# Kernel optimization log

Measured on AMD Instinct MI355X. Metric: run time of the kernel, lower is better.

The kernel has to match this reference:

```python
"""One inference step of a 4-layer hybrid decoder trunk (RWKV-7 time mixing || chunked causal gMLP spatial gating).

Each layer: h -> RMSNorm -> ONE combined input projection whose columns are partitioned into
  RWKV-7 branch : r, k, v (D_R each), decay low-rank down (R_W), in-context-rate low-rank down (R_A)
                  [these columns pass through a learned width-2 token shift], SiLU gate (D_R)
  SGU branch    : u, v (D_G each), SiLU gate (D_G)
  merge gates   : gate_a, gate_b (D_MODEL each)
RWKV-7 branch: wkv7 per-token recurrence S_t = S_{t-1}(diag(w_t) - kk_t (kk_t*a_t)^T) + v_t k_t^T, y_t = S_t r_t,
  per-head group norm + bonus term, times SiLU gate, projected to D_MODEL.
SGU branch: u * (W_s LN(v) + b) with W_s a lower-triangular 128x128 position-mixing matrix per channel group
  applied inside 128-aligned chunks, times SiLU gate, projected to D_MODEL.
Merge: sigmoid(gate_a)*A + sigmoid(gate_b)*B, then one output projection, residual add. Final RMSNorm.

Inputs:
  x_prompt    (BATCH, SEQ, D_MODEL)      new sequences, positions 0..SEQ-1
  x_sample    (DEC_BATCH, DEC_SEQ, D_MODEL) new tokens at positions PAST_LEN..PAST_LEN+DEC_SEQ-1
  state_wkv   (DEPTH, DEC_BATCH, H_R, HEAD, HEAD)  RWKV-7 matrix state (value x key) per layer
  state_shift (DEPTH, DEC_BATCH, 1, D_SHIFT)       last pre-shift row of the token-shifted projection columns
  + weights (stacked over DEPTH).
Output tuple:
  y_prompt          (BATCH, SEQ, D_MODEL)
  y_sample          (DEC_BATCH, DEC_SEQ, D_MODEL)
  new_wkv_prompt    (DEPTH, BATCH, H_R, HEAD, HEAD)
  new_shift_prompt  (DEPTH, BATCH, 1, D_SHIFT)
  new_wkv_sample    (DEPTH, DEC_BATCH, H_R, HEAD, HEAD)
  new_shift_sample  (DEPTH, DEC_BATCH, 1, D_SHIFT)
  new_chunk_v_sample(DEPTH, DEC_BATCH, DEC_SEQ, D_G)  normalised SGU v rows of the new chunk
"""
import jax, jax.numpy as jnp
from jax import lax

D_MODEL = 2048
BATCH = 4
SEQ = 2048
DEPTH = 4
DEC_BATCH = 128
DEC_SEQ = 8

HEAD = 64
D_R = D_MODEL // 2
H_R = D_R // HEAD
R_W = 64
R_A = 64
D_SHIFT = 3 * D_R + R_W + R_A
CHUNK = 128
D_G = D_MODEL // 2
N_GROUPS = 8
GW = D_G // N_GROUPS
N_IN = D_SHIFT + D_R + 3 * D_G + 2 * D_MODEL
RMS_EPS = 1e-6
LN_EPS = 1e-5
GN_EPS = 64e-5


def rms_norm(x, g):
    xf = x.astype(jnp.float32)
    y = xf * lax.rsqrt(jnp.mean(xf * xf, axis=-1, keepdims=True) + RMS_EPS)
    return (y * g).astype(x.dtype)


def layer_norm(x, g, b):
    xf = x.astype(jnp.float32)
    mu = jnp.mean(xf, axis=-1, keepdims=True)
    var = jnp.mean(jnp.square(xf - mu), axis=-1, keepdims=True)
    return ((xf - mu) * lax.rsqrt(var + LN_EPS) * g + b).astype(x.dtype)


def wkv7_scan(S0, r, w, k, v, a, b):
    """Per-token RWKV-7 recurrence. r,w,k,v,a,b: (B,T,H,HEAD) f32; S0: (B,H,HEAD_v,HEAD_k)."""
    def step(S, inp):
        r_t, w_t, k_t, v_t, a_t, b_t = inp
        Sa = jnp.einsum('bhvk,bhk->bhv', S, a_t)
        S = S * w_t[:, :, None, :] + Sa[..., None] * b_t[:, :, None, :] + v_t[..., None] * k_t[:, :, None, :]
        y = jnp.einsum('bhvk,bhk->bhv', S, r_t)
        return S, y
    xs = tuple(jnp.swapaxes(t, 0, 1) for t in (r, w, k, v, a, b))
    S, ys = lax.scan(step, S0, xs)
    return S, jnp.swapaxes(ys, 0, 1)


def chunk_spatial_mix(vn, sgu_w, sgu_b):
    """Causal chunked position mixing. vn: (B,T,D_G); chunks of CHUNK start at multiples of CHUNK.
    T is either a multiple of CHUNK (prompt) or < CHUNK (first rows of a new chunk, sample)."""
    Bn, T, _ = vn.shape
    L = CHUNK if T % CHUNK == 0 else T
    C = T // L
    vr = vn.reshape(Bn, C, L, N_GROUPS, GW)
    mask = jnp.tril(jnp.ones((L, L), vn.dtype))
    Wm = sgu_w[:, :L, :L] * mask
    s = jnp.einsum('gts,bcsgd->bctgd', Wm, vr) + jnp.transpose(sgu_b[:, :L])[None, None, :, :, None]
    return s.reshape(Bn, T, D_G)


def mixer_layer(h, shift_prev, S0, norm_g, w_in, shift_mu, w0, w2, a0, a2, k_k, k_a, r_k,
                lnx_g, lnx_b, sgu_ln_g, sgu_ln_b, sgu_w, sgu_b, w_proj_a, w_proj_b, w_out):
    Bn, T, _ = h.shape
    xn = rms_norm(h, norm_g)
    z = xn @ w_in
    zs = z[..., :D_SHIFT]
    zs_prev = jnp.concatenate([shift_prev.astype(z.dtype), zs[:, :-1]], axis=1)
    zs_mix = zs + (zs_prev - zs) * shift_mu
    new_shift = zs[:, -1:]
    r, k, v, wd, ad = jnp.split(zs_mix, [D_R, 2 * D_R, 3 * D_R, 3 * D_R + R_W], axis=-1)
    g_r, u, vg, g_g, gate_a, gate_b = jnp.split(
        z[..., D_SHIFT:], [D_R, D_R + D_G, D_R + 2 * D_G, D_R + 3 * D_G, D_R + 3 * D_G + D_MODEL], axis=-1)

    f32 = jnp.float32
    r, k, v, wd, ad = (t.astype(f32) for t in (r, k, v, wd, ad))
    w_log = -jax.nn.softplus(-(w0 + jnp.tanh(wd) @ w2)) - 0.5
    decay = jnp.exp(-jnp.exp(w_log))
    a_gate = jax.nn.sigmoid(a0 + ad @ a2)
    kk = (k * k_k).reshape(Bn, T, H_R, HEAD)
    kk = kk / jnp.maximum(jnp.linalg.norm(kk, axis=-1, keepdims=True), 1e-12)
    k = k * (1.0 + (a_gate - 1.0) * k_a)
    hs = lambda t: t.reshape(Bn, T, H_R, HEAD)
    rh, kh, vh, ah = hs(r), hs(k), hs(v), hs(a_gate)
    S, y = wkv7_scan(S0.astype(f32), rh, hs(decay), kh, vh, -kk, kk * ah)
    mu = jnp.mean(y, axis=-1, keepdims=True)
    var = jnp.mean(jnp.square(y - mu), axis=-1, keepdims=True)
    y = (y - mu) * lax.rsqrt(var + GN_EPS) * lnx_g.reshape(H_R, HEAD) + lnx_b.reshape(H_R, HEAD)
    y = y + jnp.sum(rh * kh * r_k, axis=-1, keepdims=True) * vh
    y = y.reshape(Bn, T, D_R).astype(h.dtype)
    ya = (y * jax.nn.silu(g_r)) @ w_proj_a

    vn = layer_norm(vg, sgu_ln_g, sgu_ln_b)
    s = chunk_spatial_mix(vn, sgu_w, sgu_b)
    yb = (u * s * jax.nn.silu(g_g)) @ w_proj_b

    m = jax.nn.sigmoid(gate_a) * ya + jax.nn.sigmoid(gate_b) * yb
    return h + m @ w_out, new_shift, S, vn


def setup_inputs(seed: int = 0) -> dict:
    key = jax.random.key(seed)
    ks = jax.random.split(key, 32)
    nrm = lambda k, shape, s: jax.random.normal(k, shape, jnp.float32) * s
    return {
        "x_prompt": nrm(ks[0], (BATCH, SEQ, D_MODEL), 1.0),
        "x_sample": nrm(ks[1], (DEC_BATCH, DEC_SEQ, D_MODEL), 1.0),
        "state_wkv": nrm(ks[2], (DEPTH, DEC_BATCH, H_R, HEAD, HEAD), 0.3),
        "state_shift": nrm(ks[3], (DEPTH, DEC_BATCH, 1, D_SHIFT), 1.0),
        "norm_g": 1.0 + nrm(ks[4], (DEPTH, D_MODEL), 0.05),
        "w_in": nrm(ks[5], (DEPTH, D_MODEL, N_IN), D_MODEL ** -0.5),
        "shift_mu": jax.random.uniform(ks[6], (DEPTH, D_SHIFT), jnp.float32, 0.1, 0.9),
        "w0": nrm(ks[7], (DEPTH, D_R), 0.5),
        "w2": nrm(ks[8], (DEPTH, R_W, D_R), 0.5 * R_W ** -0.5),
        "a0": nrm(ks[9], (DEPTH, D_R), 0.1),
        "a2": nrm(ks[10], (DEPTH, R_A, D_R), R_A ** -0.5),
        "k_k": 0.85 + nrm(ks[11], (DEPTH, D_R), 0.05),
        "k_a": 1.0 + nrm(ks[12], (DEPTH, D_R), 0.05),
        "r_k": nrm(ks[13], (DEPTH, H_R, HEAD), 0.1),
        "lnx_g": 1.0 + nrm(ks[14], (DEPTH, D_R), 0.05),
        "lnx_b": nrm(ks[15], (DEPTH, D_R), 0.02),
        "sgu_ln_g": 1.0 + nrm(ks[16], (DEPTH, D_G), 0.05),
        "sgu_ln_b": nrm(ks[17], (DEPTH, D_G), 0.02),
        "sgu_w": nrm(ks[18], (DEPTH, N_GROUPS, CHUNK, CHUNK), CHUNK ** -0.5),
        "sgu_b": 1.0 + nrm(ks[19], (DEPTH, N_GROUPS, CHUNK), 0.1),
        "w_proj_a": nrm(ks[20], (DEPTH, D_R, D_MODEL), D_R ** -0.5),
        "w_proj_b": nrm(ks[21], (DEPTH, D_G, D_MODEL), D_G ** -0.5),
        "w_out": nrm(ks[22], (DEPTH, D_MODEL, D_MODEL), D_MODEL ** -0.5),
        "final_norm_g": 1.0 + nrm(ks[23], (D_MODEL,), 0.05),
    }


def reference(x_prompt, x_sample, state_wkv, state_shift, norm_g, w_in, shift_mu, w0, w2, a0, a2,
              k_k, k_a, r_k, lnx_g, lnx_b, sgu_ln_g, sgu_ln_b, sgu_w, sgu_b, w_proj_a, w_proj_b,
              w_out, final_norm_g):
    hp, hs = x_prompt, x_sample
    wkv_p, shift_p, wkv_s, shift_s, chunk_v_s = [], [], [], [], []
    shift0 = jnp.zeros((BATCH, 1, D_SHIFT), x_prompt.dtype)
    S0 = jnp.zeros((BATCH, H_R, HEAD, HEAD), jnp.float32)
    for l in range(DEPTH):
        lp = (norm_g[l], w_in[l], shift_mu[l], w0[l], w2[l], a0[l], a2[l], k_k[l], k_a[l], r_k[l],
              lnx_g[l], lnx_b[l], sgu_ln_g[l], sgu_ln_b[l], sgu_w[l], sgu_b[l],
              w_proj_a[l], w_proj_b[l], w_out[l])
        hp, sh_p, S_p, _ = mixer_layer(hp, shift0, S0, *lp)
        hs, sh_s, S_s, vn_s = mixer_layer(hs, state_shift[l], state_wkv[l], *lp)
        wkv_p.append(S_p)
        shift_p.append(sh_p)
        wkv_s.append(S_s.astype(state_wkv.dtype))
        shift_s.append(sh_s.astype(state_shift.dtype))
        chunk_v_s.append(vn_s)
    y_prompt = rms_norm(hp, final_norm_g)
    y_sample = rms_norm(hs, final_norm_g)
    return (y_prompt, y_sample, jnp.stack(wkv_p), jnp.stack(shift_p), jnp.stack(wkv_s),
            jnp.stack(shift_s), jnp.stack(chunk_v_s))
```

## Files before the change

kernel.hip:

```cpp
#include <hip/hip_runtime.h>
#include <hip/hip_cooperative_groups.h>
#include <cstdio>
namespace cg = cooperative_groups;

#ifndef MK_SINGLE
#define MK_SINGLE 1
#endif

#define LAS __attribute__((address_space(3)))
typedef unsigned short bf16_t;
typedef short bf16x8 __attribute__((ext_vector_type(8)));
typedef float f32x4 __attribute__((ext_vector_type(4)));
typedef float f32x2 __attribute__((ext_vector_type(2)));
typedef unsigned u32x4 __attribute__((ext_vector_type(4)));
typedef unsigned u32x2 __attribute__((ext_vector_type(2)));

constexpr int DM = 2048, DEPTH = 4;
constexpr int MP = 8192, MS = 1024, MT = 9216;
constexpr int DSH = 3200;
constexpr int NP = 11520;
constexpr int NIN = 11392;
constexpr int C_R = 0, C_K = 1024, C_V = 2048, C_WD = 3072, C_AD = 3136, C_GR = 3200, C_U = 4224, C_VG = 5248, C_GG = 6272, C_GA = 7296, C_GB = 9344;
constexpr size_t O_YP = 0, O_WKVP = 18874368, O_SHP = 19922944, O_WKVS = 19974144, O_SHS = 53528576, O_CV = 55166976;
constexpr int NPHASE = 1 + 7 * DEPTH;

constexpr int XCD_BAR_WORDS_C = 3456;
struct Params { const float* in[24]; float* out; char* ws; };
constexpr size_t al256(size_t x) { return (x + 255) & ~(size_t)255; }
constexpr size_t WS_WINT = 0;
constexpr size_t WS_PABT = WS_WINT + al256((size_t)DEPTH * NP * DM * 2);
constexpr size_t WS_WOT = WS_PABT + al256((size_t)DEPTH * DM * DM * 2);
constexpr size_t WS_XN = WS_WOT + al256((size_t)DEPTH * DM * DM * 2);
constexpr size_t WS_Z = WS_XN + al256((size_t)MT * DM * 2);
constexpr size_t WS_VNT = WS_Z + al256((size_t)MT * NP * 2);
constexpr size_t WS_VNTS = WS_VNT + al256((size_t)64 * 1024 * 128 * 2);
constexpr size_t WS_YAB = WS_VNTS + al256((size_t)128 * 1024 * 8 * 2);
constexpr size_t WS_M = WS_YAB + al256((size_t)MT * DM * 2);
constexpr size_t WS_H = WS_M + al256((size_t)MT * DM * 2);
constexpr size_t WS_REC = WS_H + al256((size_t)MT * DM * 4);
constexpr size_t WS_YBUF = WS_REC + al256((size_t)MT * 16 * 384 * 4);
constexpr size_t WS_W2T = WS_YBUF + al256((size_t)MT * 1024 * 4);
constexpr size_t WS_A2T = WS_W2T + al256((size_t)DEPTH * 1024 * 64 * 2);
constexpr size_t WS_BAR = WS_A2T + al256((size_t)DEPTH * 1024 * 64 * 2);
constexpr size_t WS_END = WS_BAR + al256((size_t)XCD_BAR_WORDS_C * 4);
#define P_X_PROMPT (p.in[0])
#define P_X_SAMPLE (p.in[1])
#define P_STATE_WKV (p.in[2])
#define P_STATE_SHIFT (p.in[3])
#define P_NORM_G (p.in[4])
#define P_W_IN (p.in[5])
#define P_SHIFT_MU (p.in[6])
#define P_W0 (p.in[7])
#define P_W2 (p.in[8])
#define P_A0 (p.in[9])
#define P_A2 (p.in[10])
#define P_K_K (p.in[11])
#define P_K_A (p.in[12])
#define P_R_K (p.in[13])
#define P_LNX_G (p.in[14])
#define P_LNX_B (p.in[15])
#define P_SGU_LN_G (p.in[16])
#define P_SGU_LN_B (p.in[17])
#define P_SGU_W (p.in[18])
#define P_SGU_B (p.in[19])
#define P_W_PROJ_A (p.in[20])
#define P_W_PROJ_B (p.in[21])
#define P_W_OUT (p.in[22])
#define P_FINAL_G (p.in[23])
#define P_WINT ((bf16_t*)(p.ws + WS_WINT))
#define P_PABT ((bf16_t*)(p.ws + WS_PABT))
#define P_WOT ((bf16_t*)(p.ws + WS_WOT))
#define P_XN ((bf16_t*)(p.ws + WS_XN))
#define P_Z ((bf16_t*)(p.ws + WS_Z))
#define P_VNT ((bf16_t*)(p.ws + WS_VNT))
#define P_VNTS ((bf16_t*)(p.ws + WS_VNTS))
#define P_YAB ((bf16_t*)(p.ws + WS_YAB))
#define P_M ((bf16_t*)(p.ws + WS_M))
#define P_H ((float*)(p.ws + WS_H))
#define P_REC ((float*)(p.ws + WS_REC))
#define P_YBUF ((float*)(p.ws + WS_YBUF))
#define P_W2T ((bf16_t*)(p.ws + WS_W2T))
#define P_A2T ((bf16_t*)(p.ws + WS_A2T))

extern __shared__ __attribute__((aligned(16))) unsigned char smem_raw[];

__device__ __forceinline__ int otid() { int t = threadIdx.x; asm volatile("" : "+v"(t)); return t; }
__device__ __forceinline__ float bf2f(bf16_t v) { return __uint_as_float(((unsigned)v) << 16); }
__device__ __forceinline__ float bflo(unsigned v) { return __uint_as_float(v << 16); }
__device__ __forceinline__ float bfhi(unsigned v) { return __uint_as_float(v & 0xffff0000u); }
__device__ __forceinline__ unsigned pk_bf16(float lo, float hi) { unsigned r; asm("v_cvt_pk_bf16_f32 %0, %1, %2" : "=v"(r) : "v"(lo), "v"(hi)); return r; }
template <int CTRL> __device__ __forceinline__ float dppf(float x) { return __int_as_float(__builtin_amdgcn_update_dpp(0, __float_as_int(x), CTRL, 0xF, 0xF, true)); }
__device__ __forceinline__ float red16(float x) { x += dppf<0xB1>(x); x += dppf<0x4E>(x); x += dppf<0x141>(x); x += dppf<0x140>(x); return x; }
__device__ __forceinline__ void red16x2(float& x, float& y) { x += dppf<0xB1>(x); y += dppf<0xB1>(y); x += dppf<0x4E>(x); y += dppf<0x4E>(y); x += dppf<0x141>(x); y += dppf<0x141>(y); x += dppf<0x140>(x); y += dppf<0x140>(y); }
__device__ __forceinline__ float red32(float x) { x = red16(x); x += __shfl_xor(x, 16); return x; }
__device__ __forceinline__ float red64(float x) { x = red16(x); x += __shfl_xor(x, 16); x += __shfl_xor(x, 32); return x; }
__device__ __forceinline__ float sigmoidf_(float x) { return __builtin_amdgcn_rcpf(1.f + __expf(-x)); }
__device__ __forceinline__ float tanhf_(float x) { const float e = __expf(2.f * fminf(fmaxf(x, -15.f), 15.f)); return 1.f - 2.f * __builtin_amdgcn_rcpf(1.f + e); }
__device__ __forceinline__ float siluf_(float x) { return x * __builtin_amdgcn_rcpf(1.f + __expf(-x)); }

namespace pg8 {
constexpr int BM = 256, BK = 64, HALF = 128, HTB = HALF * BK * 2, STAGE_BYTES = 8 * HTB, NXCD = 8, WGM = 8;
__device__ __forceinline__ int lds_byte(int r, int c) { const int st = (r >> 4) * 2 + (c >> 5), rr = r & 15, cc = c & 31, ob = rr * 64 + cc * 2; return st * 1024 + (ob ^ (((ob >> 9) & 1) << 5)); }
__device__ __forceinline__ void stage_rc(int b, int& R, int& C) { const int st = b / 1024, sb = b % 1024, swz = sb ^ (((sb >> 9) & 1) << 5); R = (st >> 1) * 16 + swz / 64; C = (st & 1) * 32 + (swz % 64) / 2; }
__device__ __forceinline__ int perm32(int rho) { const int n = rho >> 4, i = rho & 15; return 8 * (i >> 2) + 4 * n + (i & 3); }
struct Unit { int pm, pn, seg; };
struct Gemm { const bf16_t* A; const bf16_t* Bt; int M, N, K; };
struct StaticOrder {
    int nM, nN, nwg, G, c;
    __device__ void init(int M, int N, int G_, int c_, int split_ = 0) { nM = M / BM; nN = N / BM; nwg = nM * nN; G = G_; c = c_; split = split_; }
    int split;
    __device__ bool next(int i, Unit& u) const {
        u.seg = split ? (i & 1) : 0; if (split) i >>= 1;
        const long L = (long)i * G + c; if (L >= nwg) return false;
        int wgid = (int)L; { const int q = nwg / NXCD, r = nwg % NXCD, xcd = wgid % NXCD, off = wgid / NXCD; wgid = (xcd < r ? xcd * (q + 1) : r * (q + 1) + (xcd - r) * q) + off; }
        const int nig = WGM * nN, gid = wgid / nig, fm = gid * WGM, gsz = (nM - fm) < WGM ? (nM - fm) : WGM;
        u.pm = fm + ((wgid % nig) % gsz); u.pn = (wgid % nig) / gsz; return true;
    }
};

template <class Epi, class Sched>
__device__ __forceinline__ void gemm_phase(LAS unsigned char* lds, const Gemm g, const Sched& S, const Epi& E) {
    const int tid = otid(), wid = __builtin_amdgcn_readfirstlane(tid >> 6), lane = tid & 63, wr = wid >> 2, wc = wid & 3, fr = lane & 15, fq = lane >> 4;
    const int ld = g.K, nt = Epi::SPLIT2 ? g.K / BK / 2 : g.K / BK;
// ... 201 lines not shown
    }
}

__device__ void phase_prep(const Params& p, int l) {
    LAS float* sm = (LAS float*)smem_raw;
    LAS bf16_t* twb = (LAS bf16_t*)sm;
    LAS bf16_t* adb = twb + 16 * 72;
    LAS float* red = sm + 1152;
    LAS float* lwla = sm + 2048;
    const int tid = otid(), lane = tid & 63, wv = tid >> 6;
    const int c = tid * 2;
    const float* mu = P_SHIFT_MU + l * DSH;
    for (int i = tid; i < 2 * 8 * 72 / 2; i += 512) { const int m_ = i / 288, r_ = i % 288; ((LAS unsigned*)(twb + m_ * 16 * 72 + 8 * 72))[r_] = 0u; }
    for (int item = blockIdx.x; item < MT / 8; item += gridDim.x) {
        const int row0 = item * 8;
        const bool samp = row0 >= MP;
        const int sb = (row0 - MP) >> 3, pb = row0 >> 11, t0 = row0 & 2047;
        const bf16_t* zr = P_Z + (size_t)row0 * NP;
        const float* sprev = P_STATE_SHIFT + (size_t)(l * 128 + (samp ? sb : 0)) * DSH;
        const bool zprev = (!samp) && (t0 == 0);
        {
            const int j = tid & 127, col = C_WD + j, tp = tid >> 7;
            const float m_ = mu[col];
#pragma unroll
            for (int tt = 0; tt < 2; ++tt) { const int t = tp * 2 + tt;
                const float cur = bf2f(zr[(size_t)t * NP + col]);
                float prv;
                if (t == 0) prv = samp ? sprev[col] : (zprev ? 0.f : bf2f(*(zr + col - NP))); else prv = bf2f(zr[(size_t)(t - 1) * NP + col]);
                const float mix = cur + (prv - cur) * m_;
                if (j < 64) twb[t * 72 + j] = (bf16_t)(pk_bf16(tanhf_(mix), 0.f) & 0xffffu); else adb[t * 72 + j - 64] = (bf16_t)(pk_bf16(mix, 0.f) & 0xffffu); }
        }
        unsigned vgw[8];
#pragma unroll
        for (int t = 0; t < 8; ++t) vgw[t] = *(const unsigned*)(zr + (size_t)t * NP + C_VG + c);
        float rm[8][2], km[8][2], vm[8][2];
#pragma unroll
        for (int sec = 0; sec < 3; ++sec) { const int col = sec * 1024 + c;
            float p0, p1;
            if (samp) { const f32x2 s2 = *(const f32x2*)(sprev + col); p0 = s2[0]; p1 = s2[1]; }
            else if (zprev) { p0 = 0.f; p1 = 0.f; }
            else { const unsigned w = *(const unsigned*)(zr + col - NP); p0 = bflo(w); p1 = bfhi(w); }
            const f32x2 m2 = *(const f32x2*)(mu + col);
#pragma unroll
            for (int t = 0; t < 8; ++t) { const unsigned w = *(const unsigned*)(zr + (size_t)t * NP + col); const float c0 = bflo(w), c1 = bfhi(w);
                const float x0 = c0 + (p0 - c0) * m2[0], x1 = c1 + (p1 - c1) * m2[1];
                if (sec == 0) { rm[t][0] = x0; rm[t][1] = x1; } else if (sec == 1) { km[t][0] = x0; km[t][1] = x1; } else { vm[t][0] = x0; vm[t][1] = x1; }
                p0 = c0; p1 = c1; } }
        __syncthreads();
        {
            const int fr = lane & 15, fq = lane >> 4;
            bf16x8 aw[2], aa[2];
#pragma unroll
            for (int ks = 0; ks < 2; ++ks) { aw[ks] = *(const LAS bf16x8*)(twb + fr * 72 + ks * 32 + fq * 8); aa[ks] = *(const LAS bf16x8*)(adb + fr * 72 + ks * 32 + fq * 8); }
            const bf16_t* w2t = P_W2T + ((size_t)l * 1024 + wv * 128 + fr) * 64 + fq * 8;
            const bf16_t* a2t = P_A2T + ((size_t)l * 1024 + wv * 128 + fr) * 64 + fq * 8;
#pragma unroll
            for (int nt = 0; nt < 8; ++nt) {
                f32x4 dw = (f32x4){0.f, 0.f, 0.f, 0.f}, da = (f32x4){0.f, 0.f, 0.f, 0.f};
#pragma unroll
                for (int ks = 0; ks < 2; ++ks) { const bf16x8 bw = *(const bf16x8*)(w2t + nt * 16 * 64 + ks * 32), ba = *(const bf16x8*)(a2t + nt * 16 * 64 + ks * 32);
                    dw = __builtin_amdgcn_mfma_f32_16x16x32_bf16(aw[ks], bw, dw, 0, 0, 0); da = __builtin_amdgcn_mfma_f32_16x16x32_bf16(aa[ks], ba, da, 0, 0, 0); }
                if (fq < 2) { const int ch = wv * 128 + nt * 16 + fr;
#pragma unroll
                    for (int r = 0; r < 4; ++r) *(LAS f32x2*)(lwla + ((fq * 4 + r) * 1024 + ch) * 2) = (f32x2){dw[r], da[r]}; }
            }
        }
        __syncthreads();
        float lw[8][2], la[8][2];
        { const f32x2 w0v = *(const f32x2*)(P_W0 + l * 1024 + c), a0v = *(const f32x2*)(P_A0 + l * 1024 + c);
#pragma unroll
          for (int t = 0; t < 8; ++t) { const f32x4 v = *(const LAS f32x4*)(lwla + (t * 1024 + c) * 2);
              lw[t][0] = w0v[0] + v[0]; la[t][0] = a0v[0] + v[1]; lw[t][1] = w0v[1] + v[2]; la[t][1] = a0v[1] + v[3]; } }
        {
            const f32x2 kkv = *(const f32x2*)(P_K_K + l * 1024 + c), kav = *(const f32x2*)(P_K_A + l * 1024 + c);
            const int hh = c >> 6, cc = c & 63;
#pragma unroll
            for (int t = 0; t < 8; ++t) {
                float dec[2], ag[2], kk[2], kp[2];
#pragma unroll
                for (int e = 0; e < 2; ++e) { const float y = -lw[t][e]; const float sp = fmaxf(y, 0.f) + __logf(1.f + __expf(-fabsf(y)));
                    const float wl = -sp - 0.5f; dec[e] = __expf(-__expf(wl)); ag[e] = sigmoidf_(la[t][e]); kk[e] = km[t][e] * kkv[e]; kp[e] = km[t][e] * (1.f + (ag[e] - 1.f) * kav[e]); }
                const float ss = red32(kk[0] * kk[0] + kk[1] * kk[1]);
                const float inv = __builtin_amdgcn_rsqf(fmaxf(ss, 1e-24f));
                float* rc = P_REC + ((size_t)(row0 + t) * 16 + hh) * 384 + cc;
                *(f32x2*)(rc) = (f32x2){rm[t][0], rm[t][1]};
                *(f32x2*)(rc + 64) = (f32x2){dec[0], dec[1]};
                *(f32x2*)(rc + 128) = (f32x2){kp[0], kp[1]};
                *(f32x2*)(rc + 192) = (f32x2){vm[t][0], vm[t][1]};
                *(f32x2*)(rc + 256) = (f32x2){-kk[0] * inv, -kk[1] * inv};
                *(f32x2*)(rc + 320) = (f32x2){kk[0] * inv * ag[0], kk[1] * inv * ag[1]};
            }
        }
        {
            float x[8][2];
#pragma unroll
            for (int t = 0; t < 8; ++t) { x[t][0] = bflo(vgw[t]); x[t][1] = bfhi(vgw[t]); }
#pragma unroll
            for (int t = 0; t < 8; ++t) { const float s1 = red64(x[t][0] + x[t][1]), s2 = red64(x[t][0] * x[t][0] + x[t][1] * x[t][1]);
                if (lane == 0) { red[wv * 16 + t] = s1; red[wv * 16 + 8 + t] = s2; } }
            __syncthreads();
            const f32x2 gv = *(const f32x2*)(P_SGU_LN_G + l * 1024 + c), bv = *(const f32x2*)(P_SGU_LN_B + l * 1024 + c);
            float vn[8][2];
#pragma unroll
            for (int t = 0; t < 8; ++t) { float s1 = 0.f, s2 = 0.f;
#pragma unroll
                for (int w = 0; w < 8; ++w) { s1 += red[w * 16 + t]; s2 += red[w * 16 + 8 + t]; }
                const float mean = s1 * (1.f / 1024.f), var = fmaxf(s2 * (1.f / 1024.f) - mean * mean, 0.f), rstd = rsqrtf(var + 1e-5f);
                vn[t][0] = (x[t][0] - mean) * rstd * gv[0] + bv[0]; vn[t][1] = (x[t][1] - mean) * rstd * gv[1] + bv[1]; }
#pragma unroll
            for (int e = 0; e < 2; ++e) { u32x4 o; o[0] = pk_bf16(vn[0][e], vn[1][e]); o[1] = pk_bf16(vn[2][e], vn[3][e]); o[2] = pk_bf16(vn[4][e], vn[5][e]); o[3] = pk_bf16(vn[6][e], vn[7][e]);
                if (samp) *(u32x4*)(P_VNTS + ((size_t)sb * 1024 + c + e) * 8) = o;
                else *(u32x4*)(P_VNT + ((size_t)(pb * 16 + (t0 >> 7)) * 1024 + c + e) * 128 + (t0 & 127)) = o; }
            if (samp) {
#pragma unroll
                for (int t = 0; t < 8; ++t) *(f32x2*)(p.out + O_CV + ((size_t)(l * 128 + sb) * 8 + t) * 1024 + c) = (f32x2){vn[t][0], vn[t][1]};
            }
        }
        if (samp) { for (int col = tid; col < DSH; col += 512) p.out[O_SHS + (size_t)(l * 128 + sb) * DSH + col] = bf2f(zr[(size_t)7 * NP + col]); }
        else if (t0 == 2040) { for (int col = tid; col < DSH; col += 512) p.out[O_SHP + (size_t)(l * 4 + pb) * DSH + col] = bf2f(zr[(size_t)7 * NP + col]); }
        __syncthreads();
    }
}

#define WAVE_SYNC() do { asm volatile("s_waitcnt lgkmcnt(0)" ::: "memory"); __builtin_amdgcn_wave_barrier(); } while (0)
__device__ __forceinline__ float dot4(const f32x4 a, const f32x4 b) { return a[0] * b[0] + a[1] * b[1] + a[2] * b[2] + a[3] * b[3]; }

__device__ void scan_prompt_unit(const Params& p, int l, int unit, int wv, int lane, LAS float* lw) {
    const int bh = unit >> 2, b = bh >> 4, h = bh & 15;
    const int rg = lane >> 4, kq = lane & 15;
    const int v0 = (unit & 3) * 16 + wv * 4 + rg;
    const float* recb = P_REC + ((size_t)(b * 2048) * 16 + h) * 384;
    float* yb = P_YBUF + (size_t)(b * 2048) * 1024 + h * 64 + v0;
    constexpr size_t TS = 16 * 384;
    LAS float* lv = lw + 16 * 5 * 64;
    LAS float* ly = lv + 64;
    f32x4 s = (f32x4){0.f, 0.f, 0.f, 0.f};
    f32x4 nxA[4][5], nxB[4][5]; float nvA, nvB;
#define SCAN_LOAD_BATCH(nx, nv, tb_) do { \
        _Pragma("unroll") for (int j = 0; j < 4; ++j) { const float* rp = recb + (size_t)((tb_) + rg + 4 * j) * TS + kq * 4; \
            nx[j][0] = *(const f32x4*)(rp); nx[j][1] = *(const f32x4*)(rp + 64); nx[j][2] = *(const f32x4*)(rp + 128); nx[j][3] = *(const f32x4*)(rp + 256); nx[j][4] = *(const f32x4*)(rp + 320); } \
        nv = recb[(size_t)((tb_) + kq) * TS + 192 + v0]; } while (0)
#define SCAN_BATCH(nx, nv, tb_) do { \
        WAVE_SYNC(); \
        _Pragma("unroll") for (int j = 0; j < 4; ++j) \
            _Pragma("unroll") for (int i = 0; i < 5; ++i) *(LAS f32x4*)(lw + ((rg + 4 * j) * 5 + i) * 64 + kq * 4) = nx[j][i]; \
        lv[kq * 4 + rg] = nv; \
        WAVE_SYNC(); \
        if ((tb_) + 32 < 2048) SCAN_LOAD_BATCH(nx, nv, (tb_) + 32); \
        f32x4 a4 = *(const LAS f32x4*)(lw + 3 * 64 + kq * 4); \
        float pa = dot4(s, a4), py = 0.f; \
        _Pragma("unroll") for (int q = 0; q < 16; ++q) { \
            const LAS float* lc = lw + q * 5 * 64 + kq * 4; \
            const f32x4 w4 = *(const LAS f32x4*)(lc + 64), k4 = *(const LAS f32x4*)(lc + 128), b4 = *(const LAS f32x4*)(lc + 256), r4 = *(const LAS f32x4*)(lc); \
            const float vv = lv[q * 4 + rg]; \
            f32x4 a4n = a4; \
            if (q < 15) a4n = *(const LAS f32x4*)(lc + 5 * 64 + 192); \
            if (q > 0) { red16x2(pa, py); ly[(q - 1) * 4 + rg] = py; } else pa = red16(pa); \
            s = s * w4 + vv * k4 + pa * b4; \
            py = dot4(s, r4); \
            if (q < 15) pa = dot4(s, a4n); \
            a4 = a4n; } \
        py = red16(py); ly[15 * 4 + rg] = py; \
        asm volatile("s_waitcnt lgkmcnt(0)" ::: "memory"); \
        yb[(size_t)((tb_) + kq) * 1024] = ly[kq * 4 + rg]; } while (0)
    SCAN_LOAD_BATCH(nxA, nvA, 0);
    SCAN_LOAD_BATCH(nxB, nvB, 16);
    for (int tb = 0; tb < 2048; tb += 32) {
        SCAN_BATCH(nxA, nvA, tb);
        SCAN_BATCH(nxB, nvB, tb + 16);
    }
#undef SCAN_BATCH
#undef SCAN_LOAD_BATCH
    *(f32x4*)(p.out + O_WKVP + ((size_t)((l * 4 + b) * 16 + h) * 64 + v0) * 64 + kq * 4) = s;
}

__device__ void scan_sample_item(const Params& p, int l, int item, int lane, LAS float* lw) {
    const int b = item >> 4, h = item & 15;
    const int rg = lane >> 4, kq = lane & 15;
    const size_t sbase = (size_t)((l * 128 + b) * 16 + h) * 4096;
    const float* S0 = P_STATE_WKV + sbase;
    f32x4 s[16];
#pragma unroll
    for (int i = 0; i < 16; ++i) s[i] = *(const f32x4*)(S0 + (rg * 16 + i) * 64 + kq * 4);
    const float* recb = P_REC + ((size_t)(MP + b * 8) * 16 + h) * 384;
    float nx[6];
#pragma unroll
    for (int j = 0; j < 6; ++j) nx[j] = recb[j * 64 + lane];
    for (int t = 0; t < 8; ++t) {
        WAVE_SYNC();
#pragma unroll
        for (int j = 0; j < 6; ++j) lw[j * 64 + lane] = nx[j];
        WAVE_SYNC();
        if (t < 7) {
#pragma unroll
            for (int j = 0; j < 6; ++j) nx[j] = recb[(size_t)(t + 1) * 16 * 384 + j * 64 + lane];
        }
        const f32x4 r4 = *(const LAS f32x4*)(lw + 0 * 64 + kq * 4), w4 = *(const LAS f32x4*)(lw + 1 * 64 + kq * 4), k4 = *(const LAS f32x4*)(lw + 2 * 64 + kq * 4),
                    a4 = *(const LAS f32x4*)(lw + 4 * 64 + kq * 4), b4 = *(const LAS f32x4*)(lw + 5 * 64 + kq * 4);
        float ysel = 0.f;
#pragma unroll
        for (int i4 = 0; i4 < 4; ++i4) {
            const f32x4 vv = *(const LAS f32x4*)(lw + 3 * 64 + rg * 16 + i4 * 4);
#pragma unroll
            for (int ii = 0; ii < 4; ++ii) { const int i = i4 * 4 + ii;
                const float sa = red16(dot4(s[i], a4));
                s[i] = s[i] * w4 + vv[ii] * k4 + sa * b4;
                const float y = red16(dot4(s[i], r4));
                ysel = (kq == i) ? y : ysel; }
        }
        P_YBUF[(size_t)(MP + b * 8 + t) * 1024 + h * 64 + rg * 16 + kq] = ysel;
    }
    float* So = p.out + O_WKVS + sbase;
#pragma unroll
    for (int i = 0; i < 16; ++i) *(f32x4*)(So + (rg * 16 + i) * 64 + kq * 4) = s[i];
}

__device__ void sgu_prompt_item(const Params& p, int l, int item, int lane) {
    const int slab = item & 7, g = (item >> 3) & 7, bc = item >> 6;
    const int fr = lane & 15, fq = lane >> 4;
    const bf16_t* vb = P_VNT + ((size_t)(bc * 1024 + g * 128 + slab * 16 + fr)) * 128 + fq * 8;
    bf16x8 vf[4];
#pragma unroll
    for (int ks = 0; ks < 4; ++ks) vf[ks] = *(const bf16x8*)(vb + ks * 32);
    const float* Wg = P_SGU_W + (size_t)(l * 8 + g) * 16384;
    const float* bg = P_SGU_B + (size_t)(l * 8 + g) * 128;
    const int ch = g * 128 + slab * 16 + fq * 4;
#pragma unroll
    for (int tt = 0; tt < 8; ++tt) {
        f32x4 acc = (f32x4){0.f, 0.f, 0.f, 0.f};
        const int t = tt * 16 + fr;
#pragma unroll
        for (int ks = 0; ks <= tt / 2; ++ks) {
            const int s0 = ks * 32 + fq * 8;
            const f32x4 wa = *(const f32x4*)(Wg + t * 128 + s0), wb = *(const f32x4*)(Wg + t * 128 + s0 + 4);
            float wv[8] = {wa[0], wa[1], wa[2], wa[3], wb[0], wb[1], wb[2], wb[3]};
#pragma unroll
            for (int j = 0; j < 8; ++j) wv[j] = (s0 + j <= t) ? wv[j] : 0.f;
            u32x4 pk; pk[0] = pk_bf16(wv[0], wv[1]); pk[1] = pk_bf16(wv[2], wv[3]); pk[2] = pk_bf16(wv[4], wv[5]); pk[3] = pk_bf16(wv[6], wv[7]);
            bf16x8 wf; __builtin_memcpy(&wf, &pk, 16);
            acc = __builtin_amdgcn_mfma_f32_16x16x32_bf16(vf[ks], wf, acc, 0, 0, 0);
        }
        const size_t row = (size_t)bc * 128 + t;
        const float sbv = bg[t];
        const u32x2 uu = *(const u32x2*)(P_Z + row * NP + C_U + ch), gg = *(const u32x2*)(P_Z + row * NP + C_GG + ch);
        const float o0 = bflo(uu[0]) * (acc[0] + sbv) * siluf_(bflo(gg[0])), o1 = bfhi(uu[0]) * (acc[1] + sbv) * siluf_(bfhi(gg[0]));
        const float o2 = bflo(uu[1]) * (acc[2] + sbv) * siluf_(bflo(gg[1])), o3 = bfhi(uu[1]) * (acc[3] + sbv) * siluf_(bfhi(gg[1]));
        u32x2 o; o[0] = pk_bf16(o0, o1); o[1] = pk_bf16(o2, o3);
        *(u32x2*)(P_YAB + row * DM + 1024 + ch) = o;
    }
}

__device__ void sgu_sample_item(const Params& p, int l, int item, int lane) {
    const int b = item >> 4, ch = (item & 15) * 64 + lane, g = ch >> 7;
    const u32x4 vv = *(const u32x4*)(P_VNTS + ((size_t)b * 1024 + ch) * 8);
    float vn[8] = {bflo(vv[0]), bfhi(vv[0]), bflo(vv[1]), bfhi(vv[1]), bflo(vv[2]), bfhi(vv[2]), bflo(vv[3]), bfhi(vv[3])};
    const float* Wg = P_SGU_W + (size_t)(l * 8 + g) * 16384;
    const float* bg = P_SGU_B + (size_t)(l * 8 + g) * 128;
#pragma unroll
    for (int t = 0; t < 8; ++t) {
        float sacc = bg[t];
#pragma unroll
        for (int s = 0; s <= t; ++s) sacc += Wg[t * 128 + s] * vn[s];
        const size_t row = (size_t)MP + b * 8 + t;
        const float u = bf2f(P_Z[row * NP + C_U + ch]), gg = bf2f(P_Z[row * NP + C_GG + ch]);
        const float o = u * sacc * siluf_(gg);
        P_YAB[row * DM + 1024 + ch] = (bf16_t)(pk_bf16(o, 0.f) & 0xffffu);
    }
}

__device__ void phase_scan(const Params& p, int l) {
    const int tid = otid(), lane = tid & 63, wv = __builtin_amdgcn_readfirstlane(tid >> 6);
    LAS float* lw = (wv < 4) ? (LAS float*)smem_raw + wv * 6144 : (LAS float*)smem_raw + 24576 + (wv - 4) * 2048;
#ifndef REP_PR
#define REP_PR 1
#endif
#ifndef REP_IT
#define REP_IT 1
#endif
    if (wv < 4) {
      for (int rr = 0; rr < REP_PR; ++rr)
        for (int u0 = blockIdx.x; u0 < 256; u0 += gridDim.x) { const int unit = (gridDim.x == 256) ? ((u0 & 7) * 32 + (u0 >> 3)) : u0; scan_prompt_unit(p, l, unit, wv, lane, lw); }
    } else {
        const int nw = gridDim.x * 4;
      for (int rr = 0; rr < REP_IT; ++rr)
        for (int it = blockIdx.x * 4 + (wv - 4); it < 2048 + 4096 + 2048; it += nw) {
            if (it < 2048) scan_sample_item(p, l, it, lane, lw);
            else if (it < 6144) sgu_prompt_item(p, l, it - 2048, lane);
            else sgu_sample_item(p, l, it - 6144, lane);
        }
        if (l + 1 < DEPTH) phase_convert(p, l + 1, blockIdx.x * 4 + (wv - 4), nw);
    }
}

__device__ void phase_post(const Params& p, int l) {
    const int lane = otid() & 63, gw = blockIdx.x * 8 + (otid() >> 6), nw = gridDim.x * 8;
    const int hg = lane >> 4, kq = lane & 15;
    for (int it = gw; it < MT * 4; it += nw) {
        const int row = it >> 2, h = (it & 3) * 4 + hg, ch = h * 64 + kq * 4;
        const f32x4 y = *(const f32x4*)(P_YBUF + (size_t)row * 1024 + ch);
        const float* rc = P_REC + ((size_t)row * 16 + h) * 384 + kq * 4;
        const f32x4 r4 = *(const f32x4*)(rc), k4 = *(const f32x4*)(rc + 128), v4 = *(const f32x4*)(rc + 192);
        const f32x4 rk = *(const f32x4*)(P_R_K + (size_t)l * 1024 + ch);
        const float mean = red16(y[0] + y[1] + y[2] + y[3]) * (1.f / 64.f);
        const f32x4 d = y - mean;
        const float var = red16(dot4(d, d)) * (1.f / 64.f);
        const float rs = rsqrtf(var + 64e-5f);
        const float srk = red16(r4[0] * k4[0] * rk[0] + r4[1] * k4[1] * rk[1] + r4[2] * k4[2] * rk[2] + r4[3] * k4[3] * rk[3]);
        const f32x4 lg = *(const f32x4*)(P_LNX_G + (size_t)l * 1024 + ch), lb = *(const f32x4*)(P_LNX_B + (size_t)l * 1024 + ch);
        const u32x2 gr = *(const u32x2*)(P_Z + (size_t)row * NP + C_GR + ch);
        const f32x4 yo = d * rs * lg + lb + srk * v4;
        u32x2 o; o[0] = pk_bf16(yo[0] * siluf_(bflo(gr[0])), yo[1] * siluf_(bfhi(gr[0]))); o[1] = pk_bf16(yo[2] * siluf_(bflo(gr[1])), yo[3] * siluf_(bfhi(gr[1])));
        *(u32x2*)(P_YAB + (size_t)row * DM + ch) = o;
    }
}


#define XB_TMO      128
#define XB_XCNT(j)  (256  + 64 * (j))
#define XB_XSUB(j)  (1280 + 64 * (j))
#define XB_XGEN(j)  (2304 + 64 * (j))
#define XB_TOP      3328
#define XB_TOPGEN   3392
#define XCD_BAR_WORDS 3456
#define XB_SPIN_CAP (1u << 20)
__device__ __forceinline__ unsigned xb_ld(unsigned* p)              { return __hip_atomic_load(p, __ATOMIC_RELAXED, __HIP_MEMORY_SCOPE_AGENT); }
__device__ __forceinline__ unsigned xb_add(unsigned* p, unsigned v) { return __hip_atomic_fetch_add(p, v, __ATOMIC_RELAXED, __HIP_MEMORY_SCOPE_AGENT); }
__device__ __forceinline__ unsigned xb_xcc_id() { return (unsigned)__builtin_amdgcn_s_getreg((3 << 11) | 20) & 0xFu; }
#define XB_SPIN(cond, bar) do { unsigned _sp = 0; while (cond) { __builtin_amdgcn_s_sleep(1); \
    if ((++_sp & 255u) == 0u) { if (xb_ld(&(bar)[XB_TMO])) break; if (_sp > XB_SPIN_CAP) { atomicAdd(&(bar)[XB_TMO], 1u); break; } } } } while (0)
struct XcdBarrier { unsigned* bar; unsigned x; volatile LAS unsigned* st; };
__device__ __forceinline__ XcdBarrier xcd_barrier_post(unsigned* bar, volatile LAS unsigned* st) {
    XcdBarrier b; b.bar = bar; b.x = xb_xcc_id(); b.st = st;
    if (threadIdx.x == 0) (void)xb_add(&bar[XB_XCNT(b.x)], 1u);
    return b;
}
__device__ __forceinline__ void xcd_barrier_complete(unsigned* bar, unsigned x, unsigned& nloc, unsigned& nx) {
    const unsigned G = gridDim.x * gridDim.y * gridDim.z;
    unsigned sum, cnt, mine, sp = 0u;
    for (;;) {
        sum = 0u; cnt = 0u; mine = 0u;
#pragma unroll
        for (unsigned j = 0; j < 16; ++j) { const unsigned c = xb_ld(&bar[XB_XCNT(j)]); sum += c; cnt += (c > 0u) ? 1u : 0u; mine = (j == x) ? c : mine; }
        if (sum == G) break;
        __builtin_amdgcn_s_sleep(1);
        if ((++sp & 255u) == 0u) { if (xb_ld(&bar[XB_TMO])) break; if (sp > XB_SPIN_CAP) { atomicAdd(&bar[XB_TMO], 1u); break; } }
    }
    nloc = mine > 0u ? mine : 1u; nx = cnt > 0u ? cnt : 1u;
}
__device__ __forceinline__ void xcd_barrier(const XcdBarrier& b) {
    asm volatile("s_waitcnt vmcnt(0)" ::: "memory");
    __syncthreads();
    if (threadIdx.x == 0) {
        unsigned* bar = b.bar;
        __builtin_amdgcn_s_waitcnt(0);
        unsigned nloc = b.st[0], nx = b.st[1];
        if (nloc == 0u) { xcd_barrier_complete(bar, b.x, nloc, nx); b.st[0] = nloc; b.st[1] = nx; }
        const unsigned old = xb_add(&bar[XB_XSUB(b.x)], 1u);
        const unsigned gen = old / nloc;
        if (old + 1u == (gen + 1u) * nloc) {
            __builtin_amdgcn_fence(__ATOMIC_RELEASE, "agent");
            asm volatile("s_waitcnt vmcnt(0)" ::: "memory");
            const unsigned og = xb_add(&bar[XB_TOP], 1u);
            const unsigned tg = og / nx;
            if (og + 1u == (tg + 1u) * nx) xb_add(&bar[XB_TOPGEN], 1u);
            else XB_SPIN(xb_ld(&bar[XB_TOPGEN]) == tg, bar);
            __builtin_amdgcn_fence(__ATOMIC_ACQUIRE, "agent");
            xb_add(&bar[XB_XGEN(b.x)], 1u);
            asm volatile("s_waitcnt vmcnt(0)" ::: "memory");
        } else {
            XB_SPIN(xb_ld(&bar[XB_XGEN(b.x)]) == gen, bar);
            __builtin_amdgcn_fence(__ATOMIC_ACQUIRE, "agent");
            asm volatile("s_waitcnt vmcnt(0)" ::: "memory");
        }
    }
    __syncthreads();
}

template <int ST> __device__ __forceinline__ void run_stage(const Params& p, int l) {
    LAS unsigned char* lds = (LAS unsigned char*)smem_raw;
    pg8::StaticOrder S;
    if (ST == 7) { { const int gw = blockIdx.x * 8 + (otid() >> 6), lane = otid() & 63;
                     if (gw < 128) { const int l2 = gw >> 5, m2 = (gw >> 4) & 1, u2 = gw & 15;
                         conv_unit((m2 ? P_A2 : P_W2) + (size_t)l2 * 64 * 1024, 64, 1024, 1024, (m2 ? P_A2T : P_W2T) + (size_t)l2 * 1024 * 64, 64, u2, lane); } }
                   phase_convert(p, 0, blockIdx.x * 8 + (otid() >> 6), gridDim.x * 8); phase_rmsnorm(P_X_PROMPT, P_X_SAMPLE, P_NORM_G, P_XN, nullptr); }
// ... 99 lines not shown
```

Baseline: 4.962 ms.

## Pack RWKV recurrence inputs into bf16/f32 interleaved layout and retile SGU v buffer

The per-token recurrence record shrinks from six fp32 vectors (384 floats per head-row) to 256 floats. r, k', -kk_hat and kk_hat*a are stored as interleaved bf16 pairs, while decay and v stay fp32 and are interleaved together. The prompt scan, sample scan and post-processing loaders are rewritten to unpack this layout, which cuts the write and read bandwidth of the record buffer. The normalised SGU v buffer is also relaid into 8-row tiles so the MFMA operand loads read contiguous 16-byte vectors. Rounding r and k to bf16 changes numerics in the recurrence and may reduce accuracy.

```diff
diff --git a/kernel.hip b/kernel.hip
--- a/kernel.hip
+++ b/kernel.hip
@@ -38,7 +38,8 @@
 constexpr size_t WS_M = WS_YAB + al256((size_t)MT * DM * 2);
 constexpr size_t WS_H = WS_M + al256((size_t)MT * DM * 2);
 constexpr size_t WS_REC = WS_H + al256((size_t)MT * DM * 4);
-constexpr size_t WS_YBUF = WS_REC + al256((size_t)MT * 16 * 384 * 4);
+constexpr int RECF = 256;
+constexpr size_t WS_YBUF = WS_REC + al256((size_t)MT * 16 * RECF * 4);
 constexpr size_t WS_W2T = WS_YBUF + al256((size_t)MT * 1024 * 4);
 constexpr size_t WS_A2T = WS_W2T + al256((size_t)DEPTH * 1024 * 64 * 2);
 constexpr size_t WS_BAR = WS_A2T + al256((size_t)DEPTH * 1024 * 64 * 2);
@@ -406,13 +407,10 @@
                     const float wl = -sp - 0.5f; dec[e] = __expf(-__expf(wl)); ag[e] = sigmoidf_(la[t][e]); kk[e] = km[t][e] * kkv[e]; kp[e] = km[t][e] * (1.f + (ag[e] - 1.f) * kav[e]); }
                 const float ss = red32(kk[0] * kk[0] + kk[1] * kk[1]);
                 const float inv = __builtin_amdgcn_rsqf(fmaxf(ss, 1e-24f));
-                float* rc = P_REC + ((size_t)(row0 + t) * 16 + hh) * 384 + cc;
-                *(f32x2*)(rc) = (f32x2){rm[t][0], rm[t][1]};
-                *(f32x2*)(rc + 64) = (f32x2){dec[0], dec[1]};
-                *(f32x2*)(rc + 128) = (f32x2){kp[0], kp[1]};
-                *(f32x2*)(rc + 192) = (f32x2){vm[t][0], vm[t][1]};
-                *(f32x2*)(rc + 256) = (f32x2){-kk[0] * inv, -kk[1] * inv};
-                *(f32x2*)(rc + 320) = (f32x2){kk[0] * inv * ag[0], kk[1] * inv * ag[1]};
+                float* rc = P_REC + ((size_t)(row0 + t) * 16 + hh) * RECF;
+                u32x4 pkd; pkd[0] = pk_bf16(rm[t][0], rm[t][1]); pkd[1] = pk_bf16(kp[0], kp[1]); pkd[2] = pk_bf16(-kk[0] * inv, -kk[1] * inv); pkd[3] = pk_bf16(kk[0] * inv * ag[0], kk[1] * inv * ag[1]);
+                *(u32x4*)(rc + (cc >> 1) * 4) = pkd;
+                *(f32x4*)(rc + 128 + (cc >> 1) * 4) = (f32x4){dec[0], dec[1], vm[t][0], vm[t][1]};
             }
         }
         {
@@ -434,7 +432,7 @@
 #pragma unroll
             for (int e = 0; e < 2; ++e) { u32x4 o; o[0] = pk_bf16(vn[0][e], vn[1][e]); o[1] = pk_bf16(vn[2][e], vn[3][e]); o[2] = pk_bf16(vn[4][e], vn[5][e]); o[3] = pk_bf16(vn[6][e], vn[7][e]);
                 if (samp) *(u32x4*)(P_VNTS + ((size_t)sb * 1024 + c + e) * 8) = o;
-                else *(u32x4*)(P_VNT + ((size_t)(pb * 16 + (t0 >> 7)) * 1024 + c + e) * 128 + (t0 & 127)) = o; }
+                else *(u32x4*)(P_VNT + (((size_t)(pb * 16 + (t0 >> 7)) * 16 + ((t0 & 127) >> 3)) * 1024 + c + e) * 8) = o; }
             if (samp) {
 #pragma unroll
                 for (int t = 0; t < 8; ++t) *(f32x2*)(p.out + O_CV + ((size_t)(l * 128 + sb) * 8 + t) * 1024 + c) = (f32x2){vn[t][0], vn[t][1]};
@@ -453,24 +451,27 @@
     const int bh = unit >> 2, b = bh >> 4, h = bh & 15;
     const int rg = lane >> 4, kq = lane & 15;
     const int v0 = (unit & 3) * 16 + wv * 4 + rg;
-    const float* recb = P_REC + ((size_t)(b * 2048) * 16 + h) * 384;
+    const float* recb = P_REC + ((size_t)(b * 2048) * 16 + h) * RECF;
     float* yb = P_YBUF + (size_t)(b * 2048) * 1024 + h * 64 + v0;
-    constexpr size_t TS = 16 * 384;
+    constexpr size_t TS = 16 * RECF;
     LAS float* lv = lw + 16 * 5 * 64;
     LAS float* ly = lv + 64;
     f32x4 s = (f32x4){0.f, 0.f, 0.f, 0.f};
-    f32x4 nxA[4][5], nxB[4][5]; float nvA, nvB;
-#define SCAN_LOAD_BATCH(nx, nv, tb_) do { \
-        _Pragma("unroll") for (int j = 0; j < 4; ++j) { const float* rp = recb + (size_t)((tb_) + rg + 4 * j) * TS + kq * 4; \
-            nx[j][0] = *(const f32x4*)(rp); nx[j][1] = *(const f32x4*)(rp + 64); nx[j][2] = *(const f32x4*)(rp + 128); nx[j][3] = *(const f32x4*)(rp + 256); nx[j][4] = *(const f32x4*)(rp + 320); } \
-        nv = recb[(size_t)((tb_) + kq) * TS + 192 + v0]; } while (0)
-#define SCAN_BATCH(nx, nv, tb_) do { \
+    u32x2 nxA[4][4], nxB[4][4]; f32x4 nwA[4], nwB[4]; float nvA, nvB;
+#define SCAN_LOAD_BATCH(nx, nw, nv, tb_) do { \
+        _Pragma("unroll") for (int j = 0; j < 4; ++j) { const float* rp = recb + (size_t)((tb_) + rg + 4 * j) * TS; \
+            const u32x4 q0 = *(const u32x4*)(rp + kq * 8), q1 = *(const u32x4*)(rp + kq * 8 + 4);     \
+            nx[j][0] = (u32x2){q0[0], q1[0]}; nx[j][1] = (u32x2){q0[1], q1[1]}; nx[j][2] = (u32x2){q0[2], q1[2]}; nx[j][3] = (u32x2){q0[3], q1[3]}; \
+            const f32x2 w0 = *(const f32x2*)(rp + 128 + kq * 8), w1 = *(const f32x2*)(rp + 128 + kq * 8 + 4); nw[j] = (f32x4){w0[0], w0[1], w1[0], w1[1]}; } \
+        nv = recb[(size_t)((tb_) + kq) * TS + 128 + (v0 >> 1) * 4 + 2 + (v0 & 1)]; } while (0)
+#define BF4(u) ((f32x4){bflo((u)[0]), bfhi((u)[0]), bflo((u)[1]), bfhi((u)[1])})
+#define SCAN_BATCH(nx, nw, nv, tb_) do { \
         WAVE_SYNC(); \
-        _Pragma("unroll") for (int j = 0; j < 4; ++j) \
-            _Pragma("unroll") for (int i = 0; i < 5; ++i) *(LAS f32x4*)(lw + ((rg + 4 * j) * 5 + i) * 64 + kq * 4) = nx[j][i]; \
+        _Pragma("unroll") for (int j = 0; j < 4; ++j) { LAS float* ls = lw + (rg + 4 * j) * 5 * 64 + kq * 4;     \
+            *(LAS f32x4*)(ls) = BF4(nx[j][0]); *(LAS f32x4*)(ls + 64) = nw[j]; *(LAS f32x4*)(ls + 128) = BF4(nx[j][1]); *(LAS f32x4*)(ls + 192) = BF4(nx[j][2]); *(LAS f32x4*)(ls + 256) = BF4(nx[j][3]); } \
         lv[kq * 4 + rg] = nv; \
         WAVE_SYNC(); \
-        if ((tb_) + 32 < 2048) SCAN_LOAD_BATCH(nx, nv, (tb_) + 32); \
+        if ((tb_) + 32 < 2048) SCAN_LOAD_BATCH(nx, nw, nv, (tb_) + 32); \
         f32x4 a4 = *(const LAS f32x4*)(lw + 3 * 64 + kq * 4); \
         float pa = dot4(s, a4), py = 0.f; \
         _Pragma("unroll") for (int q = 0; q < 16; ++q) { \
@@ -487,14 +488,15 @@
         py = red16(py); ly[15 * 4 + rg] = py; \
         asm volatile("s_waitcnt lgkmcnt(0)" ::: "memory"); \
         yb[(size_t)((tb_) + kq) * 1024] = ly[kq * 4 + rg]; } while (0)
-    SCAN_LOAD_BATCH(nxA, nvA, 0);
-    SCAN_LOAD_BATCH(nxB, nvB, 16);
+    SCAN_LOAD_BATCH(nxA, nwA, nvA, 0);
+    SCAN_LOAD_BATCH(nxB, nwB, nvB, 16);
     for (int tb = 0; tb < 2048; tb += 32) {
-        SCAN_BATCH(nxA, nvA, tb);
-        SCAN_BATCH(nxB, nvB, tb + 16);
+        SCAN_BATCH(nxA, nwA, nvA, tb);
+        SCAN_BATCH(nxB, nwB, nvB, tb + 16);
     }
 #undef SCAN_BATCH
 #undef SCAN_LOAD_BATCH
+#undef BF4
     *(f32x4*)(p.out + O_WKVP + ((size_t)((l * 4 + b) * 16 + h) * 64 + v0) * 64 + kq * 4) = s;
 }
 
@@ -506,19 +508,17 @@
     f32x4 s[16];
 #pragma unroll
     for (int i = 0; i < 16; ++i) s[i] = *(const f32x4*)(S0 + (rg * 16 + i) * 64 + kq * 4);
-    const float* recb = P_REC + ((size_t)(MP + b * 8) * 16 + h) * 384;
+    const float* recb = P_REC + ((size_t)(MP + b * 8) * 16 + h) * RECF;
     float nx[6];
-#pragma unroll
-    for (int j = 0; j < 6; ++j) nx[j] = recb[j * 64 + lane];
+#define SAMPLE_LOAD(rp_) do { const bf16_t* rb = (const bf16_t*)(rp_) + (lane >> 1) * 8 + (lane & 1); const float* rf = (rp_) + 128 + (lane >> 1) * 4 + (lane & 1); \
+        nx[0] = bf2f(rb[0]); nx[2] = bf2f(rb[2]); nx[4] = bf2f(rb[4]); nx[5] = bf2f(rb[6]); nx[1] = rf[0]; nx[3] = rf[2]; } while (0)
+    SAMPLE_LOAD(recb);
     for (int t = 0; t < 8; ++t) {
         WAVE_SYNC();
 #pragma unroll
         for (int j = 0; j < 6; ++j) lw[j * 64 + lane] = nx[j];
         WAVE_SYNC();
-        if (t < 7) {
-#pragma unroll
-            for (int j = 0; j < 6; ++j) nx[j] = recb[(size_t)(t + 1) * 16 * 384 + j * 64 + lane];
-        }
+        if (t < 7) SAMPLE_LOAD(recb + (size_t)(t + 1) * 16 * RECF);
         const f32x4 r4 = *(const LAS f32x4*)(lw + 0 * 64 + kq * 4), w4 = *(const LAS f32x4*)(lw + 1 * 64 + kq * 4), k4 = *(const LAS f32x4*)(lw + 2 * 64 + kq * 4),
                     a4 = *(const LAS f32x4*)(lw + 4 * 64 + kq * 4), b4 = *(const LAS f32x4*)(lw + 5 * 64 + kq * 4);
         float ysel = 0.f;
@@ -542,10 +542,9 @@
 __device__ void sgu_prompt_item(const Params& p, int l, int item, int lane) {
     const int slab = item & 7, g = (item >> 3) & 7, bc = item >> 6;
     const int fr = lane & 15, fq = lane >> 4;
-    const bf16_t* vb = P_VNT + ((size_t)(bc * 1024 + g * 128 + slab * 16 + fr)) * 128 + fq * 8;
     bf16x8 vf[4];
 #pragma unroll
-    for (int ks = 0; ks < 4; ++ks) vf[ks] = *(const bf16x8*)(vb + ks * 32);
+    for (int ks = 0; ks < 4; ++ks) vf[ks] = *(const bf16x8*)(P_VNT + (((size_t)bc * 16 + ks * 4 + fq) * 1024 + g * 128 + slab * 16 + fr) * 8);
     const float* Wg = P_SGU_W + (size_t)(l * 8 + g) * 16384;
     const float* bg = P_SGU_B + (size_t)(l * 8 + g) * 128;
     const int ch = g * 128 + slab * 16 + fq * 4;
@@ -622,8 +621,10 @@
     for (int it = gw; it < MT * 4; it += nw) {
         const int row = it >> 2, h = (it & 3) * 4 + hg, ch = h * 64 + kq * 4;
         const f32x4 y = *(const f32x4*)(P_YBUF + (size_t)row * 1024 + ch);
-        const float* rc = P_REC + ((size_t)row * 16 + h) * 384 + kq * 4;
-        const f32x4 r4 = *(const f32x4*)(rc), k4 = *(const f32x4*)(rc + 128), v4 = *(const f32x4*)(rc + 192);
+        const float* rc = P_REC + ((size_t)row * 16 + h) * RECF;
+        const u32x2 p0 = *(const u32x2*)(rc + kq * 8), p1 = *(const u32x2*)(rc + kq * 8 + 4);
+        const f32x2 va = *(const f32x2*)(rc + 128 + kq * 8 + 2), vb = *(const f32x2*)(rc + 128 + kq * 8 + 6);
+        const f32x4 r4 = (f32x4){bflo(p0[0]), bfhi(p0[0]), bflo(p1[0]), bfhi(p1[0])}, k4 = (f32x4){bflo(p0[1]), bfhi(p0[1]), bflo(p1[1]), bfhi(p1[1])}, v4 = (f32x4){va[0], va[1], vb[0], vb[1]};
         const f32x4 rk = *(const f32x4*)(P_R_K + (size_t)l * 1024 + ch);
         const float mean = red16(y[0] + y[1] + y[2] + y[3]) * (1.f / 64.f);
         const f32x4 d = y - mean;
```

Measured after the change: 4.902 ms. Within noise of the previous version (-1.2%).
